# Kernel tuning notes

Hardware: AMD Instinct MI355X
Metric: run time of the kernel (lower is better)

## Reference

```python
import jax, jax.numpy as jnp
from jax import lax
import numpy as np

D_MODEL = 1024
BATCH = 4
SEQ = 4096
DEPTH = 4

CHUNK = 64
N_MEM = 256
D_FF = 2816
NORM_EPS = 1e-6
RWKV_HEADS = 8
RWKV_HEAD_DIM = 64
RWKV_WIDTH = RWKV_HEADS * RWKV_HEAD_DIM
DECAY_LORA = 64
AAA_LORA = 64
MV_LORA = 32
GATE_LORA = 128
RWKV_LN_EPS = 64e-5
GLA_HEADS = 4
GLA_DK = 64
GLA_DV = 128
GLA_KW = GLA_HEADS * GLA_DK
GLA_VW = GLA_HEADS * GLA_DV
GLA_GATE_LORA = 16
GLA_TAU = 16.0
CONV_WIDTH = 4
XA_HEADS = 4
XA_HEAD_DIM = 128
XA_WIDTH = XA_HEADS * XA_HEAD_DIM
N_BRANCH = 3
BRANCH_WIDTH = 512
RWKV_COLS = 3 * RWKV_WIDTH + DECAY_LORA + AAA_LORA + GATE_LORA
GLA_QKV_COLS = 2 * GLA_KW + GLA_VW
GLA_COLS = GLA_QKV_COLS + GLA_GATE_LORA + GLA_VW
GATE_COLS = N_BRANCH * D_MODEL
W_IN_COLS = RWKV_COLS + GLA_COLS + XA_WIDTH + GATE_COLS


def split_cols(t, sizes):
    idx = np.cumsum(sizes)[:-1].tolist()
    return jnp.split(t, idx, axis=-1)


def rmsnorm(x, g):
    xf = x.astype(jnp.float32)
    y = xf * lax.rsqrt(jnp.mean(xf * xf, axis=-1, keepdims=True) + NORM_EPS)
    return (y * g.astype(jnp.float32)).astype(x.dtype)


def shift_right(t):
    return jnp.pad(t, ((0, 0), (1, 0), (0, 0)))[:, :-1]


def causal_depthwise_conv(t, w):
    s = t.shape[1]
    tp = jnp.pad(t, ((0, 0), (CONV_WIDTH - 1, 0), (0, 0)))
    out = tp[:, 0:s] * w[0]
    for j in range(1, CONV_WIDTH):
        out = out + tp[:, j:j + s] * w[j]
    return out


def swiglu_ffn(h, w_in, w_out):
    gate, up = jnp.split(h @ w_in, 2, axis=-1)
    return (jax.nn.silu(gate) * up) @ w_out


def rwkv7_mixer(u, v_first, mu, w0, w2, a0, a2, g2, k_k, k_a, r_k, ln_w, ln_b, v_mix):
    b, s, _ = u.shape
    u = u + mu * (shift_right(u) - u)
    r, k, v, wl, al, gl = split_cols(u, (RWKV_WIDTH, RWKV_WIDTH, RWKV_WIDTH, DECAY_LORA, AAA_LORA, GATE_LORA))
    if v_mix is None:
        v_first = v
    else:
        v0, v1, v2 = v_mix
        v = v + (v_first - v) * jax.nn.sigmoid(v0 + (v @ v1) @ v2)
    w_log = -jax.nn.softplus(-(w0 + jnp.tanh(wl) @ w2)) - 0.5
    a = jax.nn.sigmoid(a0 + al @ a2)
    g = jax.nn.sigmoid(gl) @ g2
    hshape = (RWKV_HEADS, RWKV_HEAD_DIM)
    heads = lambda t: t.astype(jnp.float32).reshape(b, s, *hshape)
    r_h, v_h, a_h = heads(r), heads(v), heads(a)
    kk = heads(k) * k_k.astype(jnp.float32).reshape(hshape)
    kk = kk / jnp.maximum(jnp.linalg.norm(kk, axis=-1, keepdims=True), 1e-12)
    k_h = heads(k) * (1.0 + (a_h - 1.0) * k_a.astype(jnp.float32).reshape(hshape))
    decay = jnp.exp(-jnp.exp(heads(w_log)))

    def step(state, inp):
        r_t, w_t, k_t, v_t, kk_t, a_t = inp
        sa = jnp.einsum('bhvk,bhk->bhv', state, -kk_t)
        state = (state * w_t[:, :, None, :] + sa[..., None] * (kk_t * a_t)[:, :, None, :]
                 + v_t[..., None] * k_t[:, :, None, :])
        return state, jnp.einsum('bhvk,bhk->bhv', state, r_t)

    seq_first = lambda t: jnp.moveaxis(t, 1, 0)
    s0 = jnp.zeros((b, RWKV_HEADS, RWKV_HEAD_DIM, RWKV_HEAD_DIM), jnp.float32)
    _, y = lax.scan(step, s0, tuple(seq_first(t) for t in (r_h, decay, k_h, v_h, kk, a_h)))
    y = jnp.moveaxis(y, 0, 1)
    mean = jnp.mean(y, axis=-1, keepdims=True)
    var = jnp.mean(jnp.square(y - mean), axis=-1, keepdims=True)
    yn = (y - mean) * lax.rsqrt(var + RWKV_LN_EPS) * ln_w.astype(jnp.float32).reshape(hshape) \
        + ln_b.astype(jnp.float32).reshape(hshape)
    bonus = jnp.sum(r_h * k_h * r_k.astype(jnp.float32), axis=-1, keepdims=True) * v_h
    out = (yn + bonus).reshape(b, s, RWKV_WIDTH) * g.astype(jnp.float32)
    return out.astype(u.dtype), v_first


def gla_mixer(u, conv_w, a_up, a_bias, norm_w):
    b, s, _ = u.shape
    n_chunks = s // CHUNK
    qkv, al, go = split_cols(u, (GLA_QKV_COLS, GLA_GATE_LORA, GLA_VW))
    qkv = jax.nn.silu(causal_depthwise_conv(qkv, conv_w))
    q, k, v = split_cols(qkv, (GLA_KW, GLA_KW, GLA_VW))
    log_a = jax.nn.log_sigmoid((al @ a_up + a_bias).astype(jnp.float32)) / GLA_TAU
    chunks = lambda t, d: t.astype(jnp.float32).reshape(b, n_chunks, CHUNK, GLA_HEADS, d).transpose(0, 3, 1, 2, 4)
    q = chunks(q, GLA_DK) * (GLA_DK ** -0.5)
    k = chunks(k, GLA_DK)
    v = chunks(v, GLA_DV)
    gcum = jnp.cumsum(chunks(log_a, GLA_DK), axis=3)
    qg, kg = q * jnp.exp(gcum), k * jnp.exp(-gcum)
    qr, kr = q * jnp.exp(-gcum), k * jnp.exp(gcum)
    a_past = jnp.einsum('bhntd,bhnsd->bhnts', qg, kg)
    a_future = jnp.einsum('bhntd,bhnsd->bhnts', qr, kr)
    lower = jnp.tril(jnp.ones((CHUNK, CHUNK), dtype=bool))
    intra = jnp.einsum('bhnts,bhnse->bhnte', jnp.where(lower, a_past, a_future), v)
    g_last = gcum[:, :, :, -1:, :]
    kv_chunk = jnp.einsum('bhnsd,bhnse->bhnde', k * jnp.exp(g_last - gcum), v)
    decay_chunk = jnp.exp(g_last[:, :, :, 0, :])

    def step(state, inp):
        kv_c, dec_c = inp
        return state * dec_c[..., None] + kv_c, state

    s0 = jnp.zeros((b, GLA_HEADS, GLA_DK, GLA_DV), jnp.float32)
    _, s_prev = lax.scan(step, s0, (jnp.moveaxis(kv_chunk, 2, 0), jnp.moveaxis(decay_chunk, 2, 0)))
    inter = jnp.einsum('bhntd,bhnde->bhnte', qg, jnp.moveaxis(s_prev, 0, 2))
    o = (intra + inter).transpose(0, 2, 3, 1, 4).reshape(b, s, GLA_HEADS, GLA_DV)
    o = o * lax.rsqrt(jnp.mean(o * o, axis=-1, keepdims=True) + NORM_EPS) \
        * norm_w.astype(jnp.float32).reshape(GLA_HEADS, GLA_DV)
    out = o.reshape(b, s, GLA_VW) * jax.nn.silu(go.astype(jnp.float32))
    return out.astype(u.dtype)


def memory_attention(q, mem_n, w_kv):
    b, s, _ = q.shape
    m = mem_n.shape[1]
    k, v = jnp.split(mem_n @ w_kv, 2, axis=-1)
    q = q.reshape(b, s, XA_HEADS, XA_HEAD_DIM)
    k = k.reshape(b, m, XA_HEADS, XA_HEAD_DIM)
    v = v.reshape(b, m, XA_HEADS, XA_HEAD_DIM)
    scores = jnp.einsum('bshd,bmhd->bhsm', q, k).astype(jnp.float32) * (XA_HEAD_DIM ** -0.5)
    p = jax.nn.softmax(scores, axis=-1).astype(v.dtype)
    return jnp.einsum('bhsm,bmhd->bshd', p, v).reshape(b, s, XA_WIDTH)


def setup_inputs(seed: int = 0) -> dict:
    key = jax.random.key(seed)
    ks = iter(jax.random.split(key, 40))
    nrm = lambda shape, scale: scale * jax.random.normal(next(ks), shape, jnp.float32)
    gain = lambda shape: 1.0 + nrm(shape, 0.05)
    L = DEPTH
    return {
        'x': nrm((BATCH, SEQ, D_MODEL), 1.0),
        'mem': nrm((BATCH, N_MEM, D_MODEL), 1.0),
        'ffn1_norm': gain((L, D_MODEL)),
        'ffn1_w_in': nrm((L, D_MODEL, 2 * D_FF), D_MODEL ** -0.5),
        'ffn1_w_out': nrm((L, D_FF, D_MODEL), D_FF ** -0.5),
        'mix_norm': gain((L, D_MODEL)),
        'mem_norm': gain((L, D_MODEL)),
        'w_in': nrm((L, D_MODEL, W_IN_COLS), D_MODEL ** -0.5),
        'rwkv_mu': 0.5 + nrm((L, RWKV_COLS), 0.1),
        'rwkv_w0': -1.0 + nrm((L, RWKV_WIDTH), 0.5),
        'rwkv_w2': nrm((L, DECAY_LORA, RWKV_WIDTH), 0.5 * DECAY_LORA ** -0.5),
        'rwkv_a0': nrm((L, RWKV_WIDTH), 0.1),
        'rwkv_a2': nrm((L, AAA_LORA, RWKV_WIDTH), 0.5 * AAA_LORA ** -0.5),
        'rwkv_g2': nrm((L, GATE_LORA, RWKV_WIDTH), GATE_LORA ** -0.5),
        'rwkv_k_k': 0.85 + nrm((L, RWKV_WIDTH), 0.05),
        'rwkv_k_a': 1.0 + nrm((L, RWKV_WIDTH), 0.05),
        'rwkv_r_k': nrm((L, RWKV_HEADS, RWKV_HEAD_DIM), 0.1),
        'rwkv_ln_w': gain((L, RWKV_WIDTH)),
        'rwkv_ln_b': nrm((L, RWKV_WIDTH), 0.02),
        'rwkv_v0': nrm((L - 1, RWKV_WIDTH), 0.1),
        'rwkv_v1': nrm((L - 1, RWKV_WIDTH, MV_LORA), RWKV_WIDTH ** -0.5),
        'rwkv_v2': nrm((L - 1, MV_LORA, RWKV_WIDTH), 0.5 * MV_LORA ** -0.5),
        'gla_conv': nrm((L, CONV_WIDTH, GLA_QKV_COLS), CONV_WIDTH ** -0.5),
        'gla_a_up': nrm((L, GLA_GATE_LORA, GLA_KW), GLA_GATE_LORA ** -0.5),
        'gla_a_bias': 1.0 + nrm((L, GLA_KW), 0.5),
        'gla_norm': gain((L, GLA_VW)),
        'xa_w_kv': nrm((L, D_MODEL, 2 * XA_WIDTH), D_MODEL ** -0.5),
        'w_branch': nrm((L, N_BRANCH, BRANCH_WIDTH, D_MODEL), BRANCH_WIDTH ** -0.5),
        'w_out': nrm((L, D_MODEL, D_MODEL), D_MODEL ** -0.5),
        'ffn2_norm': gain((L, D_MODEL)),
        'ffn2_w_in': nrm((L, D_MODEL, 2 * D_FF), D_MODEL ** -0.5),
        'ffn2_w_out': nrm((L, D_FF, D_MODEL), D_FF ** -0.5),
        'final_norm': gain((D_MODEL,)),
    }


def reference(x, mem, ffn1_norm, ffn1_w_in, ffn1_w_out, mix_norm, mem_norm, w_in, rwkv_mu, rwkv_w0,
              rwkv_w2, rwkv_a0, rwkv_a2, rwkv_g2, rwkv_k_k, rwkv_k_a, rwkv_r_k, rwkv_ln_w, rwkv_ln_b,
              rwkv_v0, rwkv_v1, rwkv_v2, gla_conv, gla_a_up, gla_a_bias, gla_norm, xa_w_kv, w_branch,
              w_out, ffn2_norm, ffn2_w_in, ffn2_w_out, final_norm):
    b, s, d = x.shape
    v_first = None
    for l in range(DEPTH):
        x = x + 0.5 * swiglu_ffn(rmsnorm(x, ffn1_norm[l]), ffn1_w_in[l], ffn1_w_out[l])
        h = rmsnorm(x, mix_norm[l])
        u_rwkv, u_gla, u_xa, u_gate = split_cols(h @ w_in[l], (RWKV_COLS, GLA_COLS, XA_WIDTH, GATE_COLS))
        v_mix = None if l == 0 else (rwkv_v0[l - 1], rwkv_v1[l - 1], rwkv_v2[l - 1])
        y_rwkv, v_first = rwkv7_mixer(u_rwkv, v_first, rwkv_mu[l], rwkv_w0[l], rwkv_w2[l], rwkv_a0[l],
                                      rwkv_a2[l], rwkv_g2[l], rwkv_k_k[l], rwkv_k_a[l], rwkv_r_k[l],
                                      rwkv_ln_w[l], rwkv_ln_b[l], v_mix)
        y_gla = gla_mixer(u_gla, gla_conv[l], gla_a_up[l], gla_a_bias[l], gla_norm[l])
        y_xa = memory_attention(u_xa, rmsnorm(mem, mem_norm[l]), xa_w_kv[l])
        branches = jnp.stack([y_rwkv, y_gla, y_xa], axis=2)
        gates = jax.nn.sigmoid(u_gate.reshape(b, s, N_BRANCH, d))
        merged = jnp.einsum('bsjc,jcd,bsjd->bsd', branches, w_branch[l], gates)
        x = x + merged @ w_out[l]
        x = x + 0.5 * swiglu_ffn(rmsnorm(x, ffn2_norm[l]), ffn2_w_in[l], ffn2_w_out[l])
    return rmsnorm(x, final_norm)
```

## Files before the change

kernel.hip:

```cpp
#include <hip/hip_runtime.h>
#include <hip/hip_cooperative_groups.h>
#include <cstdio>
namespace cg = cooperative_groups;
#ifndef P4SUB
#define P4SUB 7
#endif
#ifndef REP5
#define REP5 1
#endif
#ifndef REP4
#define REP4 1
#endif
#ifndef REP6
#define REP6 1
#endif
#ifndef REP0
#define REP0 1
#endif
#ifndef REPG
#define REPG 1
#endif
#ifndef REPSYNC
#define REPSYNC 1
#endif
// ... 275 lines not shown
            for (int m = 0; m < 4; ++m) { const int row = row0 + ai * 128 + m * 16; const float rs = rs8[ai][m];
#pragma unroll
                for (int bj = 0; bj < 2; ++bj) { f32x4 v0 = acc[ai][bj][m][0] * rs, v1 = acc[ai][bj][m][1] * rs;
                    unsigned q0[4], q1[4];
#pragma unroll
                    for (int j = 0; j < 4; ++j) { q0[j] = (unsigned)(sigmoidf_(v0[j]) * 255.0f + 0.5f); q1[j] = (unsigned)(sigmoidf_(v1[j]) * 255.0f + 0.5f); }
                    u32x2 w; w.x = q0[0] | (q0[1] << 8) | (q0[2] << 16) | (q0[3] << 24); w.y = q1[0] | (q1[1] << 8) | (q1[2] << 16) | (q1[3] << 24);
                    *(u32x2*)(Gt + (size_t)row * 3072 + c0 + bj * 128) = w; } }
    }
};
struct EpiMerge { static constexpr bool PERM = false; const unsigned char* Gt; float* Mg; bf16_t* Mb;
    __device__ __forceinline__ void operator()(const Acc& acc, const Unit& u, int wr, int wc, int fr, int fq) const {
        const int row0 = u.pm * 256 + wr * 64 + fr, col0 = u.pn * 256 + wc * 32 + 4 * fq;
#pragma unroll
        for (int ai = 0; ai < 2; ++ai) {
            unsigned gw[4][2][2]; u32x2 mb[4][2][2];
#pragma unroll
            for (int m = 0; m < 4; ++m)
#pragma unroll
                for (int bj = 0; bj < 2; ++bj)
#pragma unroll
                    for (int n = 0; n < 2; ++n) { const int row = row0 + ai * 128 + m * 16, col = col0 + bj * 128 + n * 16;
                        gw[m][bj][n] = *(const unsigned*)(Gt + (size_t)row * 3072 + u.z * 1024 + col);
                        mb[m][bj][n] = (u32x2){0u, 0u}; if (u.z > 0) mb[m][bj][n] = *(const u32x2*)(Mb + (size_t)row * D + col); }
#pragma unroll
            for (int m = 0; m < 4; ++m)
#pragma unroll
                for (int bj = 0; bj < 2; ++bj)
#pragma unroll
                    for (int n = 0; n < 2; ++n) { const int row = row0 + ai * 128 + m * 16, col = col0 + bj * 128 + n * 16; const unsigned g = gw[m][bj][n]; const u32x2 w = mb[m][bj][n];
                        const f32x4 gt = (f32x4){(float)(g & 0xffu), (float)((g >> 8) & 0xffu), (float)((g >> 16) & 0xffu), (float)(g >> 24)} * (1.0f / 255.0f);
                        const f32x4 v = acc[ai][bj][m][n] * gt + (f32x4){bflo(w.x), bfhi(w.x), bflo(w.y), bfhi(w.y)};
                        st_bf4(Mb + (size_t)row * D + col, v); }
        }
    }
};
struct EpiKV { static constexpr bool PERM = false; bf16_t* Kb; bf16_t* Vt; const float* rstd;
    __device__ __forceinline__ void operator()(const Acc& acc, const Unit& u, int wr, int wc, int fr, int fq) const {
        const int row0 = u.pm * 256 + wr * 64 + fr, col0 = u.pn * 256 + wc * 32 + 4 * fq;
#pragma unroll
        for (int ai = 0; ai < 2; ++ai)
#pragma unroll
            for (int m = 0; m < 4; ++m) { const int row = row0 + ai * 128 + m * 16; const float rs = rstd[row];
#pragma unroll
                for (int bj = 0; bj < 2; ++bj)
#pragma unroll
                    for (int n = 0; n < 2; ++n) { const int col = col0 + bj * 128 + n * 16; const f32x4 v = acc[ai][bj][m][n] * rs;
                        if (col < 512) st_bf4(Kb + (size_t)row * 512 + col, v);
                        else {
#pragma unroll
                            for (int j = 0; j < 4; ++j) Vt[((size_t)(row >> 8) * 512 + (col - 512 + j)) * 256 + (row & 255)] = f2bf(v[j]); } } }
    }
};

template <int MAP> __device__ __forceinline__ int colmap(int n) {
    if (MAP == 1) { const int g = n >> 5, i = n & 31; return i < 16 ? 16 * g + i : FF + 16 * g + (i - 16); }
    if (MAP == 2) { if (n < 3344) return n; if (n < 3584) return -1; return n - 240; }
    return n;
}
template <int MAP>
__device__ __forceinline__ void convT(LAS unsigned char* lds, const float* src, int ld, int coff, const float* g, bf16_t* dst, int K, int Kd, int Nd, int G, int bid, int tid) {
    const int nkt = (K + 63) >> 6, nnt = (Nd + 63) >> 6, ntile = nkt * nnt;
    LAS bf16_t* tile = (LAS bf16_t*)lds;
    for (int t = bid; t < ntile; t += G) {
        const int kt = t % nkt, ntl = t / nkt, k0 = kt * 64, n0 = ntl * 64;
        { const int nl = tid & 63, kl0 = tid >> 6, n = n0 + nl; const int c = (n < Nd) ? colmap<MAP>(n) : -1;
#pragma unroll
          for (int i = 0; i < 8; ++i) { const int kl = kl0 + 8 * i, k = k0 + kl; float v = 0.f;
              if (c >= 0 && k < K) { v = src[(size_t)k * ld + coff + c]; if (g) v *= g[k]; }
              tile[nl * 72 + kl] = f2bf(v); } }
        __syncthreads();
        { const int nl = tid >> 3, kc = (tid & 7) * 8, n = n0 + nl, k = k0 + kc;
          if (n < Nd && k < Kd) *(u32x4*)(dst + (size_t)n * Kd + k) = *(LAS u32x4*)(tile + nl * 72 + kc); }
        __syncthreads();
    }
}

template <int MAP>
__device__ __forceinline__ void convT_w(const float* src, int ld, int coff, const float* g, bf16_t* dst, int K, int Kd, int Nd, int wslot, int nslots, int lane, int tile_base) {
    const int nkt = K >> 4, nnt = (Nd + 255) >> 8, ntile = nkt * nnt;
    for (int t = ((wslot - tile_base) % nslots + nslots) % nslots; t < ntile; t += nslots) {
        const int kt = t % nkt, ntl = t / nkt, k0 = kt * 16, n = ntl * 256 + lane * 4; const int c = (n < Nd) ? colmap<MAP>(n) : -1;
        const float* sp = src + (size_t)k0 * ld + coff + (c >= 0 ? c : 0);
        f32x4 v[16];
#pragma unroll
        for (int kk = 0; kk < 16; ++kk) { v[kk] = *(const f32x4*)(sp + (size_t)kk * ld); if (g) v[kk] *= g[k0 + kk]; if (c < 0) v[kk] = (f32x4){0.f, 0.f, 0.f, 0.f}; }
        if (n < Nd) {
#pragma unroll
            for (int j = 0; j < 4; ++j) { u32x4 lo, hi;
                lo.x = cvt_pk_bf16(v[0][j], v[1][j]); lo.y = cvt_pk_bf16(v[2][j], v[3][j]); lo.z = cvt_pk_bf16(v[4][j], v[5][j]); lo.w = cvt_pk_bf16(v[6][j], v[7][j]);
                hi.x = cvt_pk_bf16(v[8][j], v[9][j]); hi.y = cvt_pk_bf16(v[10][j], v[11][j]); hi.z = cvt_pk_bf16(v[12][j], v[13][j]); hi.w = cvt_pk_bf16(v[14][j], v[15][j]);
                bf16_t* dp = dst + (size_t)(n + j) * Kd + k0; *(u32x4*)dp = lo; *(u32x4*)(dp + 8) = hi; }
        }
    }
}

template <int K>
__device__ __forceinline__ void wave_gemm(f32x4 (&acc)[4][4], LAS const unsigned char* A, int sA, const bf16_t* Bt, int fr, int fq) {
#pragma unroll
    for (int m = 0; m < 4; ++m)
#pragma unroll
        for (int n = 0; n < 4; ++n) acc[m][n] = (f32x4){0.f, 0.f, 0.f, 0.f};
#pragma unroll
    for (int ks = 0; ks < K / 32; ++ks) { bf16x8 a[4], b[4];
#pragma unroll
        for (int m = 0; m < 4; ++m) a[m] = *(LAS const bf16x8*)(A + (16 * m + fr) * sA + (ks * 32 + fq * 8) * 2);
#pragma unroll
        for (int n = 0; n < 4; ++n) b[n] = *(const bf16x8*)(Bt + (size_t)(16 * n + fr) * K + ks * 32 + fq * 8);
#pragma unroll
        for (int m = 0; m < 4; ++m)
#pragma unroll
            for (int n = 0; n < 4; ++n) acc[m][n] = mfma16(b[n], a[m], acc[m][n]); }
}

template <int K>
__device__ __forceinline__ void row_gemm(f32x4 (&acc)[4], LAS const unsigned char* Arow, const bf16_t* Bt, int fr, int fq) {
    bf16x8 bw[K / 32][4];
#pragma unroll
    for (int ks = 0; ks < K / 32; ++ks)
#pragma unroll
        for (int n = 0; n < 4; ++n) bw[ks][n] = *(const bf16x8*)(Bt + (size_t)(16 * n + fr) * K + ks * 32 + fq * 8);
#pragma unroll
    for (int n = 0; n < 4; ++n) acc[n] = (f32x4){0.f, 0.f, 0.f, 0.f};
#pragma unroll
    for (int ks = 0; ks < K / 32; ++ks) { const bf16x8 a = *(LAS const bf16x8*)(Arow + (ks * 32 + fq * 8) * 2);
#pragma unroll
        for (int n = 0; n < 4; ++n) acc[n] = mfma16(bw[ks][n], a, acc[n]); }
}

struct PrepArgs { const bf16_t* U; const float *mu, *w0, *a0, *kk_, *ka, *rk, *v0; const bf16_t *w2t, *a2t, *g2t, *v1t, *v2t; float* vfirst; float* Wd; float* V; bf16_t* RKKB; bf16_t* Go; float* Bon; int layer; };

__device__ __forceinline__ f32x4 shifted4(const bf16_t* Ut, bool has_prev, int c, const float* mu) {
    const f32x4 u = ld_bf4(Ut + c); f32x4 p = ld_bf4((has_prev ? Ut - 1792 : Ut) + c); const float pm = has_prev ? 1.0f : 0.0f; p = p * pm;
    const f32x4 m = *(const f32x4*)(mu + c); return u + m * (p - u);
}

__device__ __forceinline__ void rwkv_prep_tile(LAS unsigned char* lds, const PrepArgs& P, int tt, int tid) {
    constexpr int SW = 144, SG = 272, SV = 1040, SVV = 80;
    LAS unsigned char* LAw = lds; LAS unsigned char* LAa = lds + 9216; LAS unsigned char* LAg = lds + 18432; LAS unsigned char* LAv = lds + 35840; LAS unsigned char* LAvv = lds + 102400;
    const int t0 = tt * 64; const int s0 = t0 & (SEQ - 1);
    const int lane = tid & 63, wave = __builtin_amdgcn_readfirstlane(tid >> 6), fr = lane & 15, fq = lane >> 4;
    LAS float* PRM = (LAS float*)(lds + 107520);
    { PRM[tid] = P.mu[tid]; PRM[512 + tid] = P.mu[512 + tid]; PRM[1024 + tid] = P.mu[1024 + tid]; PRM[1536 + tid] = P.a0[tid]; PRM[2048 + tid] = P.w0[tid];
      PRM[2560 + tid] = P.kk_[tid]; PRM[3072 + tid] = P.ka[tid]; PRM[3584 + tid] = P.rk[tid]; PRM[4096 + tid] = P.v0[tid]; }
#pragma unroll 2
    for (int e = 0; e < 4; ++e) { const int idx = tid + 512 * e, i = idx >> 5, c = (idx & 31) * 8; const bf16_t* Ut = P.U + (size_t)(t0 + i) * 1792; const bool hp = s0 + i > 0;
        f32x4 x0 = shifted4(Ut, hp, 1536 + c, P.mu), x1 = shifted4(Ut, hp, 1536 + c + 4, P.mu);
        if (c < 64) {
#pragma unroll
            for (int q = 0; q < 4; ++q) { const float ea = __expf(2.f * x0[q]), eb = __expf(2.f * x1[q]); x0[q] = 1.f - 2.f / (ea + 1.f); x1[q] = 1.f - 2.f / (eb + 1.f); } }
        else if (c >= 128) {
#pragma unroll
            for (int q = 0; q < 4; ++q) { x0[q] = sigmoidf_(x0[q]); x1[q] = sigmoidf_(x1[q]); } }
        u32x4 o; o.x = cvt_pk_bf16(x0[0], x0[1]); o.y = cvt_pk_bf16(x0[2], x0[3]); o.z = cvt_pk_bf16(x1[0], x1[1]); o.w = cvt_pk_bf16(x1[2], x1[3]);
        LAS unsigned char* dstp = (c < 64) ? (LAw + i * SW + c * 2) : (c < 128) ? (LAa + i * SW + (c - 64) * 2) : (LAg + i * SG + (c - 128) * 2);
        *(LAS u32x4*)dstp = o; }
    if (P.layer > 0) {
#pragma unroll 2
        for (int e = 0; e < 8; ++e) { const int idx = tid + 512 * e, i = idx >> 6, c = (idx & 63) * 8; const bf16_t* Ut = P.U + (size_t)(t0 + i) * 1792; const bool hp = s0 + i > 0;
            const f32x4 x0 = shifted4(Ut, hp, 1024 + c, P.mu), x1 = shifted4(Ut, hp, 1024 + c + 4, P.mu);
            u32x4 o; o.x = cvt_pk_bf16(x0[0], x0[1]); o.y = cvt_pk_bf16(x0[2], x0[3]); o.z = cvt_pk_bf16(x1[0], x1[1]); o.w = cvt_pk_bf16(x1[2], x1[3]);
            *(LAS u32x4*)(LAv + i * SV + c * 2) = o; }
    }
    __syncthreads();
    if (P.layer > 0) {
        const int mt = wave >> 1, nt = wave & 1; f32x4 acc = (f32x4){0.f, 0.f, 0.f, 0.f};
#pragma unroll 4
        for (int ks = 0; ks < 16; ++ks) { const bf16x8 a = *(LAS const bf16x8*)(LAv + (16 * mt + fr) * SV + (ks * 32 + fq * 8) * 2);
            const bf16x8 b = *(const bf16x8*)(P.v1t + (size_t)(16 * nt + fr) * 512 + ks * 32 + fq * 8); acc = mfma16(b, a, acc); }
// ... 377 lines not shown
constexpr size_t WS_BAR = WS_MISC + 8192;
__device__ __forceinline__ void grid_bar(unsigned* ctr, unsigned target) {
    asm volatile("s_waitcnt vmcnt(0)" ::: "memory");
    __syncthreads();
    if (threadIdx.x == 0) {
        __builtin_amdgcn_fence(__ATOMIC_RELEASE, "agent");
        asm volatile("s_waitcnt vmcnt(0)" ::: "memory");
        __hip_atomic_fetch_add(ctr, 1u, __ATOMIC_RELAXED, __HIP_MEMORY_SCOPE_AGENT);
        while (__hip_atomic_load(ctr, __ATOMIC_RELAXED, __HIP_MEMORY_SCOPE_AGENT) < target) __builtin_amdgcn_s_sleep(2);
        __builtin_amdgcn_fence(__ATOMIC_ACQUIRE, "agent");
        asm volatile("s_waitcnt vmcnt(0)" ::: "memory");
    }
    __syncthreads();
}

#define XB_TMO      128
#define XB_XCNT(j)  (256  + 64 * (j))
#define XB_XSUB(j)  (1280 + 64 * (j))
#define XB_XGEN(j)  (2304 + 64 * (j))
#define XB_TOP      3328
#define XB_TOPGEN   3392
#define XCD_BAR_WORDS 3456
#define XB_SPIN_CAP (1u << 18)
constexpr size_t WS_XBAR2 = WS_MISC + 32768;
constexpr size_t WS_XBAR = WS_MISC + 16384;
__device__ __forceinline__ unsigned xb_ld(unsigned* p)              { return __hip_atomic_load(p, __ATOMIC_RELAXED, __HIP_MEMORY_SCOPE_AGENT); }
__device__ __forceinline__ unsigned xb_add(unsigned* p, unsigned v) { return __hip_atomic_fetch_add(p, v, __ATOMIC_RELAXED, __HIP_MEMORY_SCOPE_AGENT); }
__device__ __forceinline__ unsigned xb_xcc_id() { return (unsigned)__builtin_amdgcn_s_getreg((3 << 11) | 20) & 0xFu; }
#define XB_SPIN(cond, bar) do { unsigned _sp = 0; while (cond) { __builtin_amdgcn_s_sleep(1); \
    if ((++_sp & 255u) == 0u) { if (xb_ld(&(bar)[XB_TMO])) break; if (_sp > XB_SPIN_CAP) { atomicAdd(&(bar)[XB_TMO], 1u); break; } } } } while (0)
__device__ __forceinline__ void xcd_barrier_complete(unsigned* bar, unsigned x, unsigned& nloc, unsigned& nx, const unsigned G) {
    unsigned sum, cnt, mine, sp = 0u;
    for (;;) {
        sum = 0u; cnt = 0u; mine = 0u;
#pragma unroll
        for (unsigned j = 0; j < 16; ++j) { const unsigned c = xb_ld(&bar[XB_XCNT(j)]); sum += c; cnt += (c > 0u) ? 1u : 0u; mine = (j == x) ? c : mine; }
        if (sum == G) break;
        __builtin_amdgcn_s_sleep(1);
        if ((++sp & 255u) == 0u) { if (xb_ld(&bar[XB_TMO])) break; if (sp > XB_SPIN_CAP) { atomicAdd(&bar[XB_TMO], 1u); break; } }
    }
    nloc = mine > 0u ? mine : 1u; nx = cnt > 0u ? cnt : 1u;
}
__device__ __forceinline__ void xcd_barrier(unsigned* bar, volatile LAS unsigned* st, const unsigned total) {
    asm volatile("s_waitcnt vmcnt(0)" ::: "memory");
    __syncthreads();
    if (threadIdx.x == 0) {
        const unsigned x = xb_xcc_id();
        __builtin_amdgcn_s_waitcnt(0);
        unsigned nloc = st[0], nx = st[1];
        if (nloc == 0u) { xcd_barrier_complete(bar, x, nloc, nx, total); st[0] = nloc; st[1] = nx; }
        const unsigned old = xb_add(&bar[XB_XSUB(x)], 1u);
        const unsigned gen = old / nloc;
        if (old + 1u == (gen + 1u) * nloc) {
            __builtin_amdgcn_fence(__ATOMIC_RELEASE, "agent");
            asm volatile("s_waitcnt vmcnt(0)" ::: "memory");
            const unsigned og = xb_add(&bar[XB_TOP], 1u);
            const unsigned tg = og / nx;
            if (og + 1u == (tg + 1u) * nx) xb_add(&bar[XB_TOPGEN], 1u);
            else XB_SPIN(xb_ld(&bar[XB_TOPGEN]) == tg, bar);
            __builtin_amdgcn_fence(__ATOMIC_ACQUIRE, "agent");
            xb_add(&bar[XB_XGEN(x)], 1u);
            asm volatile("s_waitcnt vmcnt(0)" ::: "memory");
        } else {
            XB_SPIN(xb_ld(&bar[XB_XGEN(x)]) == gen, bar);
            __builtin_amdgcn_fence(__ATOMIC_ACQUIRE, "agent");
            asm volatile("s_waitcnt vmcnt(0)" ::: "memory");
        }
    }
    __syncthreads();
}

__global__ void __launch_bounds__(512) mega(Params P) {
    extern __shared__ __attribute__((aligned(16))) unsigned char lds_raw[];
    LAS unsigned char* lds = (LAS unsigned char*)lds_raw;
    cg::grid_group grid = cg::this_grid();
    volatile LAS unsigned* xst = (volatile LAS unsigned*)(lds + LDS_BYTES - 16);
    if (threadIdx.x == 0) { xst[0] = 0u; xst[1] = 0u; xst[2] = 0u; xst[3] = 0u; (void)xb_add(&((unsigned*)(P.ws + WS_XBAR))[XB_XCNT(xb_xcc_id())], 1u);
        if (blockIdx.x >= 128) (void)xb_add(&((unsigned*)(P.ws + WS_XBAR2))[XB_XCNT(xb_xcc_id())], 1u); }
    __syncthreads();

    unsigned nsub = 0;
    for (int ph = 0; ph < NL * 12 + 1; ++ph) {
        const int l = ph / 12, kph = ph - l * 12;
        if (ph == NL * 12) {
#if (PHMASK >> 12) & 1
    { PH_BEGIN
        const int lane = tid & 63, gw = bid * 8 + (tid >> 6), nw = G * 8;
        const float* fn = INP(32); const float* ssf = SS + (size_t)0 * T * 16; float* X = OUT;
        for (int r = gw; r < T; r += nw) { const float rs = row_rstd(ssf, r);
#pragma unroll
            for (int i = 0; i < 4; ++i) { const size_t o = (size_t)r * D + i * 256 + lane * 4; *(f32x4*)(X + o) = *(const f32x4*)(X + o) * rs * *(const f32x4*)(fn + i * 256 + lane * 4); } }
    }
#endif
            break;
        }
        switch (kph) {
        case 0: {
#if (PHMASK >> 0) & 1
        for (int rep = 0; rep < REP0; ++rep) {
        {
            { PH_BEGIN convT_w<1>(INP(3) + (size_t)l * D * 2 * FF, 2 * FF, 0, INP(2) + (size_t)l * D, (bf16_t*)(WB + WB_W1A), D, D, 2 * FF, bid * 8 + (tid >> 6), G * 8, tid & 63, 0); }
            { PH_BEGIN convT_w<0>(INP(4) + (size_t)l * FF * D, D, 0, nullptr, (bf16_t*)(WB + WB_W1B), FF, FF, D, bid * 8 + (tid >> 6), G * 8, tid & 63, 1408); }
            { PH_BEGIN convT_w<2>(INP(7) + (size_t)l * D * 6928, 6928, 0, INP(5) + (size_t)l * D, (bf16_t*)(WB + WB_WIN), D, D, 4096, bid * 8 + (tid >> 6), G * 8, tid & 63, 2112); }
            { PH_BEGIN convT_w<0>(INP(7) + (size_t)l * D * 6928, 6928, 3856, INP(5) + (size_t)l * D, (bf16_t*)(WB + WB_WG), D, D, 3072, bid * 8 + (tid >> 6), G * 8, tid & 63, 3136); }
            for (int j = 0; j < 3; ++j) { PH_BEGIN convT_w<0>(INP(27) + ((size_t)l * 3 + j) * 512 * D, D, 0, nullptr, (bf16_t*)(WB + WB_WBR) + (size_t)j * D * 512, 512, 512, D, bid * 8 + (tid >> 6), G * 8, tid & 63, 3904 + 128 * j); }
            { PH_BEGIN convT_w<0>(INP(28) + (size_t)l * D * D, D, 0, nullptr, (bf16_t*)(WB + WB_WO), D, D, D, bid * 8 + (tid >> 6), G * 8, tid & 63, 4288); }
            { PH_BEGIN convT_w<0>(INP(26) + (size_t)l * D * D, D, 0, INP(6) + (size_t)l * D, (bf16_t*)(WB + WB_WKV), D, D, D, bid * 8 + (tid >> 6), G * 8, tid & 63, 4544); }
            { PH_BEGIN convT_w<1>(INP(30) + (size_t)l * D * 2 * FF, 2 * FF, 0, INP(29) + (size_t)l * D, (bf16_t*)(WB + WB_W2A), D, D, 2 * FF, bid * 8 + (tid >> 6), G * 8, tid & 63, 4800); }
            { PH_BEGIN convT_w<0>(INP(31) + (size_t)l * FF * D, D, 0, nullptr, (bf16_t*)(WB + WB_W2B), FF, FF, D, bid * 8 + (tid >> 6), G * 8, tid & 63, 6208); }
            { PH_BEGIN convT_w<0>(INP(10) + (size_t)l * 64 * 512, 512, 0, nullptr, (bf16_t*)(WB + WB_LW2), 64, 64, 512, bid * 8 + (tid >> 6), G * 8, tid & 63, 6912); }
            { PH_BEGIN convT_w<0>(INP(12) + (size_t)l * 64 * 512, 512, 0, nullptr, (bf16_t*)(WB + WB_LA2), 64, 64, 512, bid * 8 + (tid >> 6), G * 8, tid & 63, 6920); }
            { PH_BEGIN convT_w<0>(INP(13) + (size_t)l * 128 * 512, 512, 0, nullptr, (bf16_t*)(WB + WB_LG2), 128, 128, 512, bid * 8 + (tid >> 6), G * 8, tid & 63, 6928); }
            if (l > 0) {
                { PH_BEGIN convT_w<0>(INP(20) + (size_t)(l - 1) * 512 * 32, 32, 0, nullptr, (bf16_t*)(WB + WB_LV1), 512, 512, 32, bid * 8 + (tid >> 6), G * 8, tid & 63, 6944); }
                { PH_BEGIN convT_w<0>(INP(21) + (size_t)(l - 1) * 32 * 512, 512, 0, nullptr, (bf16_t*)(WB + WB_LV2), 32, 32, 512, bid * 8 + (tid >> 6), G * 8, tid & 63, 6976); }
            }
            if (l == 0) { PH_BEGIN
                const int lane = tid & 63, gw = bid * 8 + (tid >> 6), nw = G * 8;
                float* rstd_mem = (float*)(ws + WS_MISC); bf16_t* MEMN = (bf16_t*)(ws + WS_MEMN);
                for (int r = gw; r < T + 1024; r += nw) {
                    const bool ism = r >= T; const float* src = ism ? INP(1) + (size_t)(r - T) * D : INP(0) + (size_t)r * D; bf16_t* dst = ism ? MEMN + (size_t)(r - T) * D : XB_ + (size_t)r * D; float q = 0.f;
#pragma unroll
                    for (int i = 0; i < 4; ++i) { const f32x4 v = *(const f32x4*)(src + i * 256 + lane * 4); st_bf4(dst + i * 256 + lane * 4, v); q += (v[0] * v[0] + v[1] * v[1]) + (v[2] * v[2] + v[3] * v[3]); }
                    q = wave_sum(q);
                    if (ism) { if (lane == 0) rstd_mem[r - T] = rsqrtf(q * (1.0f / 1024.0f) + 1e-6f); } else if (lane < 16) SS[(size_t)r * 16 + lane] = (lane == 0) ? q : 0.f;
                }
            }
        }
        }
#endif
        } break;
        case 1: {
#if (PHMASK >> 1) & 1
        for (int rep = 0; rep < REPG; ++rep) {
        { PH_BEGIN
            pg8::Gemm g{XB_, (const bf16_t*)(WB + WB_W1A), T, 2 * FF, D, D, D, 0, 0}; pg8::StaticOrder S; S.init(T, 2 * FF, G, bid, 1);
            EpiFFNa E{(bf16_t*)U_, SS + (size_t)0 * T * 16}; pg8::gemm_phase(lds, g, S, E, tid);
        }
        if ((int)blockIdx.x >= (int)gridDim.x - 16) { PH_BEGIN
            pg8::Gemm g2{(const bf16_t*)(ws + WS_MEMN), (const bf16_t*)(WB + WB_WKV), 1024, D, D, D, D, 0, 0}; pg8::StaticOrder S2; S2.init(1024, D, 16, bid - (G - 16), 1);
            EpiKV E2{KB_, VT_, (const float*)(ws + WS_MISC)}; pg8::gemm_phase(lds, g2, S2, E2, tid);
        }
        }
#endif
        } break;
        case 2: {
#if (PHMASK >> 2) & 1
        { PH_BEGIN
            pg8::Gemm g{(const bf16_t*)U_, (const bf16_t*)(WB + WB_W1B), T, D, FF, FF, FF, 0, 0}; pg8::StaticOrder S; S.init(T, D, G, bid, 1);
            EpiRes E{l == 0 ? INP(0) : OUT, OUT, XB_, SS + (size_t)1 * T * 16, 0.5f}; pg8::gemm_phase(lds, g, S, E, tid);
        }
#endif
        } break;
        case 3: {
#if (PHMASK >> 3) & 1
        for (int rep = 0; rep < REPG; ++rep) {
        { PH_BEGIN
            pg8::Gemm g{XB_, (const bf16_t*)(WB + WB_WIN), T, 4096, D, D, D, 0, 0}; pg8::StaticOrder S; S.init(T, 4096, G, bid, 1);
            EpiU E{(bf16_t*)U_, SS + (size_t)1 * T * 16}; pg8::gemm_phase(lds, g, S, E, tid);
        }
        }
#endif
        } break;
        case 4: {
#if (PHMASK >> 4) & 1
        { PH_BEGIN
            PrepArgs PA; PA.U = (const bf16_t*)(U_ + U_RWKV); PA.mu = INP(8) + (size_t)l * 1792; PA.w0 = INP(9) + (size_t)l * 512; PA.a0 = INP(11) + (size_t)l * 512;
            PA.kk_ = INP(14) + (size_t)l * 512; PA.ka = INP(15) + (size_t)l * 512; PA.rk = INP(16) + (size_t)l * 512; PA.v0 = INP(19) + (size_t)(l > 0 ? l - 1 : 0) * 512;
            PA.w2t = (const bf16_t*)(WB + WB_LW2); PA.a2t = (const bf16_t*)(WB + WB_LA2); PA.g2t = (const bf16_t*)(WB + WB_LG2); PA.v1t = (const bf16_t*)(WB + WB_LV1); PA.v2t = (const bf16_t*)(WB + WB_LV2);
            PA.vfirst = (float*)(ws + WS_VF); PA.Wd = (float*)(SC_ + SC_WD); PA.V = (float*)(SC_ + SC_V); PA.RKKB = (bf16_t*)(SC_ + SC_RKKB); PA.Go = (bf16_t*)(ws + WS_GO); PA.Bon = (float*)(ws + WS_BON); PA.layer = l;
            { const int tt = (bid & 7) * 32 + (bid >> 3); rwkv_prep_tile(lds, PA, tt, tid); }
        }
        { PH_BEGIN
            { const int x = bid & 7, j = bid >> 3, pm = 8 * x + (j & 7), h = j >> 3, b = pm >> 4, pq = pm & 15; const int pair = ((b * 4 + h) << 4) | pq;
              xa_pair(lds, (const bf16_t*)(U_ + U_XA), KB_, VT_, Y_ + (size_t)2 * T * 512, pair, tid); }
        }
        { PH_BEGIN
            GlaArgs GA; GA.Ug = (const bf16_t*)(U_ + U_GLA); GA.conv = INP(22) + (size_t)l * 4096; GA.aup = INP(23) + (size_t)l * 4096; GA.abias = INP(24) + (size_t)l * 256; GA.gnorm = INP(25) + (size_t)l * 512;
            GA.kvcT = (float*)(ws + WS_KVC); GA.dec = (float*)(ws + WS_DEC); GA.spT = (bf16_t*)(U_ + U_SPT); GA.Yg = Y_ + (size_t)T * 512;
            { const int x = bid & 7, j = bid >> 3, b = x >> 1, nhi = x & 1;
              for (int k = 0; k < 0; ++k) { const int idx = j * 2 + k, h = idx >> 5, n = nhi * 32 + (idx & 31); gla_a_tile(lds, GA, ((b * 4 + h) << 6) | n, tid); } }
        }
#endif
        } break;
        case 5: {
#if (PHMASK >> 5) & 1
        if ((int)blockIdx.x < 128) { PH_BEGIN
            const int xcd = bid & 7, j = bid >> 3, p = xcd * 4 + (j >> 2), rg = j & 3;
            rwkv_scan_unit(lds, (const float*)(SC_ + SC_WD), (const float*)(SC_ + SC_V), (const bf16_t*)(SC_ + SC_RKKB), (float*)(U_ + U_YRAW), p, rg, tid);
        } else {
            { PH_BEGIN
            GlaArgs GA; GA.Ug = (const bf16_t*)(U_ + U_GLA); GA.conv = INP(22) + (size_t)l * 4096; GA.aup = INP(23) + (size_t)l * 4096; GA.abias = INP(24) + (size_t)l * 256; GA.gnorm = INP(25) + (size_t)l * 512;
            GA.kvcT = (float*)(ws + WS_KVC); GA.dec = (float*)(ws + WS_DEC); GA.spT = (bf16_t*)(U_ + U_SPT); GA.Yg = Y_ + (size_t)T * 512;
            { const int x = bid & 7, j = (bid - 128) >> 3, b = x >> 1, nhi = x & 1;
              for (int k = 0; k < 8; ++k) { const int idx = j * 8 + k, h = idx >> 5, n = nhi * 32 + (idx & 31); gla_a_tile(lds, GA, ((b * 4 + h) << 6) | n, tid); } }
            }
            xcd_barrier((unsigned*)(P.ws + WS_XBAR2), xst + 2, 128u);
            { PH_BEGIN
            bf16_t* spT = (bf16_t*)(U_ + U_SPT); const float* DEC = (const float*)(ws + WS_DEC); const float* KVC = (const float*)(ws + WS_KVC);
            for (int i = (bid - 128) * 512 + tid; i < 16 * 128 * 64; i += 128 * 512) { const int bh = i >> 13, ed = i & 8191, d = i & 63; float st = 0.f;
                for (int n0 = 0; n0 < 64; n0 += 16) { float kv[16], dc[16];
#pragma unroll
                    for (int q = 0; q < 16; ++q) { kv[q] = KVC[((size_t)bh * 64 + n0 + q) * 8192 + ed]; dc[q] = DEC[((size_t)bh * 64 + n0 + q) * 64 + d]; }
#pragma unroll
                    for (int q = 0; q < 16; ++q) { spT[((size_t)bh * 64 + n0 + q) * 8192 + ed] = f2bf(st); st = st * dc[q] + kv[q]; } } }
            }
            xcd_barrier((unsigned*)(P.ws + WS_XBAR2), xst + 2, 128u);
            { PH_BEGIN
            GlaArgs GA; GA.Ug = (const bf16_t*)(U_ + U_GLA); GA.conv = INP(22) + (size_t)l * 4096; GA.aup = INP(23) + (size_t)l * 4096; GA.abias = INP(24) + (size_t)l * 256; GA.gnorm = INP(25) + (size_t)l * 512;
            GA.kvcT = (float*)(ws + WS_KVC); GA.dec = (float*)(ws + WS_DEC); GA.spT = (bf16_t*)(U_ + U_SPT); GA.Yg = Y_ + (size_t)T * 512;
            { const int x = bid & 7, j = (bid - 128) >> 3, b = x >> 1, nhi = x & 1;
              for (int k = 0; k < 8; ++k) { const int idx = j * 8 + k, h = idx >> 5, n = nhi * 32 + (idx & 31); gla_c_tile(lds, GA, ((b * 4 + h) << 6) | n, tid); } }
            }
        }
#endif
        } break;
        case 6: {
#if (PHMASK >> 6) & 1
        { PH_BEGIN
            const int lane = tid & 63, gw = bid * 8 + (tid >> 6), nw = G * 8;
            const float* lnw = INP(17) + (size_t)l * 512; const float* lnb = INP(18) + (size_t)l * 512; const float* Yraw = (const float*)(U_ + U_YRAW); const float* Vv = (const float*)(SC_ + SC_V);
            const float* BON = (const float*)(ws + WS_BON); const bf16_t* GO = (const bf16_t*)(ws + WS_GO); bf16_t* Y = Y_;
            const int kq = lane & 15, sub = lane >> 4;
#pragma unroll 4
            for (int it0 = gw * 4; it0 < 32 * SEQ; it0 += nw * 4) { const int it = it0 + sub; const int p = it >> 12, s = it & (SEQ - 1), b = p >> 3, h = p & 7, t = b * SEQ + s;
                const f32x4 y = *(const f32x4*)(Yraw + (size_t)it * 64 + kq * 4); const f32x4 vv = *(const f32x4*)(Vv + (size_t)it * 64 + kq * 4);
                const f32x4 gg = ld_bf4(GO + (size_t)t * 512 + h * 64 + kq * 4); const f32x4 lw = *(const f32x4*)(lnw + h * 64 + kq * 4), lb = *(const f32x4*)(lnb + h * 64 + kq * 4); const float bon = BON[(size_t)t * 8 + h];
                const float mean = row16_sum((y[0] + y[1]) + (y[2] + y[3])) * (1.0f / 64.0f); const f32x4 dl = y - mean;
                const float var = row16_sum((dl[0] * dl[0] + dl[1] * dl[1]) + (dl[2] * dl[2] + dl[3] * dl[3])) * (1.0f / 64.0f); const float rs = rsqrtf(var + 64e-5f);
                st_bf4(Y + (size_t)t * 512 + h * 64 + kq * 4, ((dl * rs) * lw + lb + vv * bon) * gg); }
        }
#endif
        } break;
        case 7: {
#if (PHMASK >> 7) & 1
        for (int rep = 0; rep < REPG; ++rep) {
        { PH_BEGIN
            pg8::Gemm g{XB_, (const bf16_t*)(WB + WB_WG), T, 3072, D, D, D, 0, 0}; pg8::StaticOrder S; S.init(T, 3072, G, bid, 1);
            EpiGate E{(unsigned char*)SC_, SS + (size_t)1 * T * 16}; pg8::gemm_phase(lds, g, S, E, tid);
        }
        }
#endif
        } break;
        case 8: {
#if (PHMASK >> 8) & 1
        for (int rep = 0; rep < REPG; ++rep) {
        { PH_BEGIN
            pg8::Gemm g{Y_, (const bf16_t*)(WB + WB_WBR), T, D, 512, 512, 512, (unsigned)T * 512u * 2u, (unsigned)D * 512u * 2u}; pg8::StaticOrder S; S.init(T, D, G, bid, 3);
            EpiMerge E{(const unsigned char*)SC_, (float*)(U_ + U_MG), (bf16_t*)(U_ + U_MGB)}; pg8::gemm_phase(lds, g, S, E, tid);
        }
        }
#endif
        } break;
        case 9: {
#if (PHMASK >> 9) & 1
        { PH_BEGIN
            pg8::Gemm g{(const bf16_t*)(U_ + U_MGB), (const bf16_t*)(WB + WB_WO), T, D, D, D, D, 0, 0}; pg8::StaticOrder S; S.init(T, D, G, bid, 1);
            EpiRes E{OUT, OUT, XB_, SS + (size_t)2 * T * 16, 1.0f}; pg8::gemm_phase(lds, g, S, E, tid);
        }
#endif
        } break;
        case 10: {
#if (PHMASK >> 10) & 1
        for (int rep = 0; rep < REPG; ++rep) {
        { PH_BEGIN
            pg8::Gemm g{XB_, (const bf16_t*)(WB + WB_W2A), T, 2 * FF, D, D, D, 0, 0}; pg8::StaticOrder S; S.init(T, 2 * FF, G, bid, 1);
            EpiFFNa E{(bf16_t*)U_, SS + (size_t)2 * T * 16}; pg8::gemm_phase(lds, g, S, E, tid);
        }
        }
#endif
        } break;
        case 11: {
#if (PHMASK >> 11) & 1
        { PH_BEGIN
            pg8::Gemm g{(const bf16_t*)U_, (const bf16_t*)(WB + WB_W2B), T, D, FF, FF, FF, 0, 0}; pg8::StaticOrder S; S.init(T, D, G, bid, 1);
            EpiRes E{OUT, OUT, XB_, SS + (size_t)0 * T * 16, 0.5f}; pg8::gemm_phase(lds, g, S, E, tid);
        }
#endif
        } break;
        default: break;
        }
        if (ph == 0) grid.sync();
        else xcd_barrier((unsigned*)(P.ws + WS_XBAR), xst, gridDim.x);
    }
}

extern "C" void kernel_launch(void* const* d_in, const int* in_sizes, int n_in, void* d_out, int out_size, void* d_ws, size_t ws_size, hipStream_t stream) {
    static int grid_blocks = 0;
    if (!grid_blocks) {
        if (n_in != 33 || ws_size < WS_END) { fprintf(stderr, "kernel_launch: need 33 inputs and %zu bytes of workspace (got %d, %zu)\n", (size_t)WS_END, n_in, ws_size); grid_blocks = -1; return; }
        int dev = 0, cus = 0, per_cu = 0;
        hipGetDevice(&dev); hipDeviceGetAttribute(&cus, hipDeviceAttributeMultiprocessorCount, dev);
        if (hipFuncSetAttribute((const void*)mega, hipFuncAttributeMaxDynamicSharedMemorySize, LDS_BYTES) != hipSuccess) { fprintf(stderr, "kernel_launch: hipFuncSetAttribute failed\n"); grid_blocks = -1; return; }
        if (hipOccupancyMaxActiveBlocksPerMultiprocessor(&per_cu, (const void*)mega, 512, LDS_BYTES) != hipSuccess || per_cu < 1) { fprintf(stderr, "kernel_launch: occupancy query says %d\n", per_cu); per_cu = 1; }
        (void)hipGetLastError();
        grid_blocks = cus * per_cu;
        if (grid_blocks != 256) { fprintf(stderr, "kernel_launch: this kernel splits a 256-workgroup grid in its scan phase (got %d)\n", grid_blocks); grid_blocks = -1; return; }
    }
    if (grid_blocks < 0) return;
    if (hipMemsetAsync((char*)d_ws + WS_BAR, 0, (WS_XBAR2 - WS_BAR) + XCD_BAR_WORDS * 4, stream) != hipSuccess) { fprintf(stderr, "kernel_launch: memset failed\n"); return; }
    Params p{};
    for (int i = 0; i < 33; ++i) p.in[i] = (const float*)d_in[i];
    p.out = (float*)d_out; p.ws = (unsigned char*)d_ws;
    void* args[] = {&p};
    hipError_t e = hipLaunchCooperativeKernel((const void*)mega, dim3(grid_blocks), dim3(512), args, LDS_BYTES, stream);
    if (e != hipSuccess) fprintf(stderr, "cooperative launch failed: %s (grid %d)\n", hipGetErrorString(e), grid_blocks);
}
```

Before: 6.428 ms.

## Move memory cross-attention into the scan phase and merge gate GEMM into phase six

New measurement: 6.330 ms. Within noise of the previous version (-1.5%).

```diff
diff --git a/kernel.hip b/kernel.hip
--- a/kernel.hip
+++ b/kernel.hip
@@ -381,9 +381,17 @@
     for (int t = ((wslot - tile_base) % nslots + nslots) % nslots; t < ntile; t += nslots) {
         const int kt = t % nkt, ntl = t / nkt, k0 = kt * 16, n = ntl * 256 + lane * 4; const int c = (n < Nd) ? colmap<MAP>(n) : -1;
         const float* sp = src + (size_t)k0 * ld + coff + (c >= 0 ? c : 0);
-        f32x4 v[16];
-#pragma unroll
-        for (int kk = 0; kk < 16; ++kk) { v[kk] = *(const f32x4*)(sp + (size_t)kk * ld); if (g) v[kk] *= g[k0 + kk]; if (c < 0) v[kk] = (f32x4){0.f, 0.f, 0.f, 0.f}; }
+        f32x4 v[16], gv[4];
+#pragma unroll
+        for (int q = 0; q < 4; ++q) gv[q] = (f32x4){1.f, 1.f, 1.f, 1.f};
+        if (g) {
+#pragma unroll
+            for (int q = 0; q < 4; ++q) gv[q] = *(const f32x4*)(g + k0 + 4 * q); }
+#pragma unroll
+        for (int kk = 0; kk < 16; ++kk) v[kk] = *(const f32x4*)(sp + (size_t)kk * ld);
+        const float cm = (c < 0) ? 0.0f : 1.0f;
+#pragma unroll
+        for (int kk = 0; kk < 16; ++kk) v[kk] = v[kk] * (gv[kk >> 2][kk & 3] * cm);
         if (n < Nd) {
 #pragma unroll
             for (int j = 0; j < 4; ++j) { u32x4 lo, hi;
@@ -927,6 +935,7 @@
     unsigned nsub = 0;
     for (int ph = 0; ph < NL * 12 + 1; ++ph) {
         const int l = ph / 12, kph = ph - l * 12;
+        if (kph == 7 && ph != NL * 12) continue;
         if (ph == NL * 12) {
 #if (PHMASK >> 12) & 1
     { PH_BEGIN
@@ -1017,10 +1026,6 @@
             { const int tt = (bid & 7) * 32 + (bid >> 3); rwkv_prep_tile(lds, PA, tt, tid); }
         }
         { PH_BEGIN
-            { const int x = bid & 7, j = bid >> 3, pm = 8 * x + (j & 7), h = j >> 3, b = pm >> 4, pq = pm & 15; const int pair = ((b * 4 + h) << 4) | pq;
-              xa_pair(lds, (const bf16_t*)(U_ + U_XA), KB_, VT_, Y_ + (size_t)2 * T * 512, pair, tid); }
-        }
-        { PH_BEGIN
             GlaArgs GA; GA.Ug = (const bf16_t*)(U_ + U_GLA); GA.conv = INP(22) + (size_t)l * 4096; GA.aup = INP(23) + (size_t)l * 4096; GA.abias = INP(24) + (size_t)l * 256; GA.gnorm = INP(25) + (size_t)l * 512;
             GA.kvcT = (float*)(ws + WS_KVC); GA.dec = (float*)(ws + WS_DEC); GA.spT = (bf16_t*)(U_ + U_SPT); GA.Yg = Y_ + (size_t)T * 512;
             { const int x = bid & 7, j = bid >> 3, b = x >> 1, nhi = x & 1;
@@ -1057,6 +1062,11 @@
             { const int x = bid & 7, j = (bid - 128) >> 3, b = x >> 1, nhi = x & 1;
               for (int k = 0; k < 8; ++k) { const int idx = j * 8 + k, h = idx >> 5, n = nhi * 32 + (idx & 31); gla_c_tile(lds, GA, ((b * 4 + h) << 6) | n, tid); } }
             }
+            { PH_BEGIN
+              const int x = bid & 7, j = (bid - 128) >> 3;
+              for (int k = 0; k < 2; ++k) { const int jj = 2 * j + k, pm = 8 * x + (jj & 7), h = jj >> 3, b = pm >> 4, pq = pm & 15;
+                  xa_pair(lds, (const bf16_t*)(U_ + U_XA), KB_, VT_, Y_ + (size_t)2 * T * 512, ((b * 4 + h) << 4) | pq, tid); }
+            }
         }
 #endif
         } break;
@@ -1067,32 +1077,31 @@
             const float* lnw = INP(17) + (size_t)l * 512; const float* lnb = INP(18) + (size_t)l * 512; const float* Yraw = (const float*)(U_ + U_YRAW); const float* Vv = (const float*)(SC_ + SC_V);
             const float* BON = (const float*)(ws + WS_BON); const bf16_t* GO = (const bf16_t*)(ws + WS_GO); bf16_t* Y = Y_;
             const int kq = lane & 15, sub = lane >> 4;
-#pragma unroll 4
-            for (int it0 = gw * 4; it0 < 32 * SEQ; it0 += nw * 4) { const int it = it0 + sub; const int p = it >> 12, s = it & (SEQ - 1), b = p >> 3, h = p & 7, t = b * SEQ + s;
-                const f32x4 y = *(const f32x4*)(Yraw + (size_t)it * 64 + kq * 4); const f32x4 vv = *(const f32x4*)(Vv + (size_t)it * 64 + kq * 4);
-                const f32x4 gg = ld_bf4(GO + (size_t)t * 512 + h * 64 + kq * 4); const f32x4 lw = *(const f32x4*)(lnw + h * 64 + kq * 4), lb = *(const f32x4*)(lnb + h * 64 + kq * 4); const float bon = BON[(size_t)t * 8 + h];
-                const float mean = row16_sum((y[0] + y[1]) + (y[2] + y[3])) * (1.0f / 64.0f); const f32x4 dl = y - mean;
-                const float var = row16_sum((dl[0] * dl[0] + dl[1] * dl[1]) + (dl[2] * dl[2] + dl[3] * dl[3])) * (1.0f / 64.0f); const float rs = rsqrtf(var + 64e-5f);
-                st_bf4(Y + (size_t)t * 512 + h * 64 + kq * 4, ((dl * rs) * lw + lb + vv * bon) * gg); }
-        }
-#endif
-        } break;
-        case 7: {
-#if (PHMASK >> 7) & 1
-        for (int rep = 0; rep < REPG; ++rep) {
+            for (int it0 = gw * 4; it0 < 32 * SEQ; it0 += nw * 16) {
+                f32x4 y[4], vv[4], gg[4], lw[4], lb[4]; float bon[4];
+#pragma unroll
+                for (int q = 0; q < 4; ++q) { const int it = it0 + q * nw * 4 + sub; const int p = it >> 12, s2 = it & (SEQ - 1), b = p >> 3, h = p & 7, t = b * SEQ + s2;
+                    y[q] = *(const f32x4*)(Yraw + (size_t)it * 64 + kq * 4); vv[q] = *(const f32x4*)(Vv + (size_t)it * 64 + kq * 4); gg[q] = ld_bf4(GO + (size_t)t * 512 + h * 64 + kq * 4);
+                    lw[q] = *(const f32x4*)(lnw + h * 64 + kq * 4); lb[q] = *(const f32x4*)(lnb + h * 64 + kq * 4); bon[q] = BON[(size_t)t * 8 + h]; }
+#pragma unroll
+                for (int q = 0; q < 4; ++q) { const int it = it0 + q * nw * 4 + sub; const int p = it >> 12, s2 = it & (SEQ - 1), b = p >> 3, h = p & 7, t = b * SEQ + s2;
+                    const float mean = row16_sum((y[q][0] + y[q][1]) + (y[q][2] + y[q][3])) * (1.0f / 64.0f); const f32x4 dl = y[q] - mean;
+                    const float var = row16_sum((dl[0] * dl[0] + dl[1] * dl[1]) + (dl[2] * dl[2] + dl[3] * dl[3])) * (1.0f / 64.0f); const float rs = rsqrtf(var + 64e-5f);
+                    st_bf4(Y + (size_t)t * 512 + h * 64 + kq * 4, ((dl * rs) * lw[q] + lb[q] + vv[q] * bon[q]) * gg[q]); } }
+        }
         { PH_BEGIN
             pg8::Gemm g{XB_, (const bf16_t*)(WB + WB_WG), T, 3072, D, D, D, 0, 0}; pg8::StaticOrder S; S.init(T, 3072, G, bid, 1);
-            EpiGate E{(unsigned char*)SC_, SS + (size_t)1 * T * 16}; pg8::gemm_phase(lds, g, S, E, tid);
-        }
+            EpiGate E{(unsigned char*)(SC_ + SC_RKKB), SS + (size_t)1 * T * 16}; pg8::gemm_phase(lds, g, S, E, tid);
         }
 #endif
         } break;
+        case 7: break;
         case 8: {
 #if (PHMASK >> 8) & 1
         for (int rep = 0; rep < REPG; ++rep) {
         { PH_BEGIN
             pg8::Gemm g{Y_, (const bf16_t*)(WB + WB_WBR), T, D, 512, 512, 512, (unsigned)T * 512u * 2u, (unsigned)D * 512u * 2u}; pg8::StaticOrder S; S.init(T, D, G, bid, 3);
-            EpiMerge E{(const unsigned char*)SC_, (float*)(U_ + U_MG), (bf16_t*)(U_ + U_MGB)}; pg8::gemm_phase(lds, g, S, E, tid);
+            EpiMerge E{(const unsigned char*)(SC_ + SC_RKKB), (float*)(U_ + U_MG), (bf16_t*)(U_ + U_MGB)}; pg8::gemm_phase(lds, g, S, E, tid);
         }
         }
 #endif
```
